# Performance work log

Measured on AMD Instinct MI355X. Metric: run time of the kernel, lower is better.

Reference implementation:

```python
import jax
import jax.numpy as jnp
from jax import lax

D_MODEL = 2048
BATCH = 4
SEQ = 2048
DEPTH = 1

GRID_W = 64
CTX_LEN = 256
HGRN_HEADS = 8
HGRN_HEAD_DIM = 128
HGRN_WIDTH = HGRN_HEADS * HGRN_HEAD_DIM
HGRN_CHUNK = 64
NA_HEADS = 8
NA_HEAD_DIM = 128
NA_WIDTH = NA_HEADS * NA_HEAD_DIM
WIN_R = 8
WIN_C = 16
ROPE_THETA = 10000.0
FFN_HIDDEN = 5632
CONV_W = 3
N_MOD = 6
EPS = 1e-6
IN_COLS = 5 * HGRN_WIDTH + 3 * NA_WIDTH + 2 * D_MODEL


def rmsnorm(x, g):
    xf = x.astype(jnp.float32)
    y = xf * lax.rsqrt(jnp.mean(xf * xf, axis=-1, keepdims=True) + EPS)
    return (y * g.astype(jnp.float32)).astype(x.dtype)


def modulate(h, shift, scale):
    return h * (1.0 + scale) + shift


def split_heads(t, n_heads):
    return t.reshape(t.shape[:-1] + (n_heads, t.shape[-1] // n_heads))


def split_columns(p):
    sizes = (HGRN_WIDTH,) * 5 + (NA_WIDTH,) * 3 + (D_MODEL, D_MODEL)
    outs, off = [], 0
    for s in sizes:
        outs.append(p[..., off:off + s])
        off += s
    return outs


def hgrn2_chunk_scan(q, logf, k, v, s0):
    bsz, L, nh, d = q.shape
    nc = L // HGRN_CHUNK

    def to_chunks(t):
        return t.reshape(bsz, nc, HGRN_CHUNK, nh, d).transpose(1, 0, 3, 2, 4)

    causal = jnp.tril(jnp.ones((HGRN_CHUNK, HGRN_CHUNK), dtype=bool))[:, :, None]

    def step(S, inp):
        qc, gc, kc, vc = inp
        cum = jnp.cumsum(gc, axis=2)
        o_inter = jnp.einsum('bhtk,bhkv->bhtv', qc * jnp.exp(cum), S)
        diff = cum[:, :, :, None, :] - cum[:, :, None, :, :]
        decay = jnp.where(causal, jnp.exp(jnp.where(causal, diff, 0.0)), 0.0)
        scores = jnp.einsum('bhtk,bhsk,bhtsk->bhts', qc, kc, decay)
        o_intra = jnp.einsum('bhts,bhsv->bhtv', scores, vc)
        last = cum[:, :, -1:, :]
        S_new = jnp.exp(last[:, :, 0, :])[..., None] * S + jnp.einsum('bhsk,bhsv->bhkv', kc * jnp.exp(last - cum), vc)
        return S_new, o_inter + o_intra

    s_fin, o = lax.scan(step, s0, (to_chunks(q), to_chunks(logf), to_chunks(k), to_chunks(v)))
    return o.transpose(1, 0, 3, 2, 4).reshape(bsz, L, nh, d), s_fin


def hgrn2_prep(q, f_logit, i_val, lb):
    f = lb + (1.0 - lb) * jax.nn.sigmoid(f_logit.astype(jnp.float32))
    return (split_heads(q.astype(jnp.float32), HGRN_HEADS),
            split_heads(jnp.log(f), HGRN_HEADS),
            split_heads(1.0 - f, HGRN_HEADS),
            split_heads(i_val.astype(jnp.float32), HGRN_HEADS))


def hgrn2_direction(ctx_in, lat_in, lb, reverse):
    ctx_t = hgrn2_prep(ctx_in[0], ctx_in[1], ctx_in[2], lb)
    lat_t = hgrn2_prep(lat_in[0], lat_in[1], lat_in[2], lb)
    if reverse:
        ctx_t = tuple(jnp.flip(t, axis=1) for t in ctx_t)
        lat_t = tuple(jnp.flip(t, axis=1) for t in lat_t)
    bsz = lat_t[0].shape[0]
    s0 = jnp.zeros((bsz, HGRN_HEADS, HGRN_HEAD_DIM, HGRN_HEAD_DIM), jnp.float32)
    o_ctx, s_ctx = hgrn2_chunk_scan(ctx_t[0], ctx_t[1], ctx_t[2], ctx_t[3], s0)
    o_lat, _ = hgrn2_chunk_scan(lat_t[0], lat_t[1], lat_t[2], lat_t[3], s_ctx)
    if reverse:
        o_ctx = jnp.flip(o_ctx, axis=1)
        o_lat = jnp.flip(o_lat, axis=1)
    return o_lat, o_ctx


def hgrn2_readout(o, g, norm_g, dtype):
    on = o * lax.rsqrt(jnp.mean(o * o, axis=-1, keepdims=True) + EPS) * norm_g.astype(jnp.float32)
    y = on.reshape(o.shape[:2] + (HGRN_WIDTH,)) * jax.nn.silu(g.astype(jnp.float32))
    return y.astype(dtype)


def qk_norm(t, g):
    tf = t.astype(jnp.float32)
    return tf * lax.rsqrt(jnp.mean(tf * tf, axis=-1, keepdims=True) + EPS) * g.astype(jnp.float32)


def axial_rope(t):
    L, d = t.shape[1], t.shape[-1]
    pos = jnp.arange(L, dtype=jnp.int32)
    row = (pos // GRID_W).astype(jnp.float32)
    col = (pos % GRID_W).astype(jnp.float32)
    half = d // 2
    nf = half // 2
    inv = ROPE_THETA ** (-jnp.arange(nf, dtype=jnp.float32) / nf)

    def rot(u, p):
        ang = p[:, None] * inv[None, :]
        cos = jnp.cos(ang)[None, :, None, :]
        sin = jnp.sin(ang)[None, :, None, :]
        u1, u2 = u[..., :nf], u[..., nf:]
        return jnp.concatenate([u1 * cos - u2 * sin, u1 * sin + u2 * cos], axis=-1)

    return jnp.concatenate([rot(t[..., :half], row), rot(t[..., half:], col)], axis=-1)


def neighbourhood_attention(q, k, v, k_ctx, v_ctx, rel_bias):
    bsz, L, nh, d = q.shape
    rows = L // GRID_W
    kr = min(WIN_R, rows)
    scale = d ** -0.5
    r = jnp.arange(rows)
    w = jnp.arange(GRID_W)
    row_start = jnp.clip(r - WIN_R // 2, 0, rows - kr)
    row_idx = row_start[:, None] + jnp.arange(kr)[None, :]
    col_start = jnp.clip(w - WIN_C // 2, 0, GRID_W - WIN_C)
    col_in = (w[None, :] >= col_start[:, None]) & (w[None, :] < col_start[:, None] + WIN_C)
    qg = q.reshape(bsz, rows, GRID_W, nh, d)
    kg = k.reshape(bsz, rows, GRID_W, nh, d)[:, row_idx]
    vg = v.reshape(bsz, rows, GRID_W, nh, d)[:, row_idx]
    s_band = jnp.einsum('brchd,brjwhd->bhrcjw', qg, kg).astype(jnp.float32) * scale
    dr = row_idx - r[:, None]
    dc = jnp.clip(w[None, :] - w[:, None], -(WIN_C - 1), WIN_C - 1)
    bias = rel_bias[:, (dr + WIN_R - 1)[:, None, :, None], (dc + WIN_C - 1)[None, :, None, :]]
    s_band = jnp.where(col_in[:, None, :], s_band + bias.astype(jnp.float32)[None], -jnp.inf)
    s_ctx = jnp.einsum('brchd,bnhd->bhrcn', qg, k_ctx).astype(jnp.float32) * scale
    n_band = kr * GRID_W
    s = jnp.concatenate([s_band.reshape(bsz, nh, rows, GRID_W, n_band), s_ctx], axis=-1)
    p = jax.nn.softmax(s, axis=-1)
    p_band = p[..., :n_band].reshape(bsz, nh, rows, GRID_W, kr, GRID_W)
    p_ctx = p[..., n_band:]
    o = jnp.einsum('bhrcjw,brjwhd->brchd', p_band, vg) + jnp.einsum('bhrcn,bnhd->brchd', p_ctx, v_ctx)
    return o.reshape(bsz, L, nh * d)


def context_attention(q, k, v):
    bsz, n, nh, d = q.shape
    s = jnp.einsum('bnhd,bmhd->bhnm', q, k).astype(jnp.float32) * (d ** -0.5)
    p = jax.nn.softmax(s, axis=-1)
    return jnp.einsum('bhnm,bmhd->bnhd', p, v).reshape(bsz, n, nh * d)


def branch_merge(y_a, y_b, gate_a, gate_b, w_a, w_b, w_o):
    z = jax.nn.sigmoid(gate_a) * (y_a @ w_a) + jax.nn.sigmoid(gate_b) * (y_b @ w_b)
    return z @ w_o


def dwconv_centred(u, w, b):
    L = u.shape[1]
    up = jnp.pad(u, ((0, 0), (1, 1), (0, 0)))
    return up[:, 0:L] * w[0] + up[:, 1:L + 1] * w[1] + up[:, 2:L + 2] * w[2] + b


def conv_ffn(h, w1, w3, cw, cb, w2):
    u = dwconv_centred(h @ w1, cw, cb)
    return (jax.nn.silu(u) * (h @ w3)) @ w2


def setup_inputs(seed: int = 0) -> dict:
    key = jax.random.key(seed)
    ks = jax.random.split(key, 24)

    def nrm(k, shape, scale):
        return jax.random.normal(k, shape, jnp.float32) * scale

    return {
        'x': nrm(ks[0], (BATCH, SEQ, D_MODEL), 1.0),
        'c': nrm(ks[1], (BATCH, D_MODEL), 1.0),
        'ctx': nrm(ks[2], (BATCH, CTX_LEN, D_MODEL), 1.0),
        'c_ctx': nrm(ks[3], (D_MODEL,), 1.0),
        'ada_w': nrm(ks[4], (DEPTH, D_MODEL, N_MOD * D_MODEL), D_MODEL ** -0.5),
        'ada_b': nrm(ks[5], (DEPTH, N_MOD * D_MODEL), 0.01),
        'norm1_g': 1.0 + nrm(ks[6], (DEPTH, D_MODEL), 0.02),
        'norm2_g': 1.0 + nrm(ks[7], (DEPTH, D_MODEL), 0.02),
        'w_in': nrm(ks[8], (DEPTH, D_MODEL, IN_COLS), D_MODEL ** -0.5),
        'hgrn_lb_logits': nrm(ks[9], (2, DEPTH + 1, HGRN_WIDTH), 0.5),
        'hgrn_norm_g': 1.0 + nrm(ks[10], (DEPTH, HGRN_HEAD_DIM), 0.02),
        'na_q_norm_g': 1.0 + nrm(ks[11], (DEPTH, NA_HEAD_DIM), 0.02),
        'na_k_norm_g': 1.0 + nrm(ks[12], (DEPTH, NA_HEAD_DIM), 0.02),
        'na_rel_bias': nrm(ks[13], (DEPTH, NA_HEADS, 2 * WIN_R - 1, 2 * WIN_C - 1), 0.1),
        'w_branch_a': nrm(ks[14], (DEPTH, HGRN_WIDTH, D_MODEL), HGRN_WIDTH ** -0.5),
        'w_branch_b': nrm(ks[15], (DEPTH, NA_WIDTH, D_MODEL), NA_WIDTH ** -0.5),
        'w_out': nrm(ks[16], (DEPTH, D_MODEL, D_MODEL), D_MODEL ** -0.5),
        'ffn_w1': nrm(ks[17], (DEPTH, D_MODEL, FFN_HIDDEN), D_MODEL ** -0.5),
        'ffn_w3': nrm(ks[18], (DEPTH, D_MODEL, FFN_HIDDEN), D_MODEL ** -0.5),
        'ffn_conv_w': nrm(ks[19], (DEPTH, CONV_W, FFN_HIDDEN), CONV_W ** -0.5),
        'ffn_conv_b': nrm(ks[20], (DEPTH, FFN_HIDDEN), 0.01),
        'ffn_w2': nrm(ks[21], (DEPTH, FFN_HIDDEN, D_MODEL), FFN_HIDDEN ** -0.5),
    }


def reference(x, c, ctx, c_ctx, ada_w, ada_b, norm1_g, norm2_g, w_in, hgrn_lb_logits, hgrn_norm_g,
              na_q_norm_g, na_k_norm_g, na_rel_bias, w_branch_a, w_branch_b, w_out,
              ffn_w1, ffn_w3, ffn_conv_w, ffn_conv_b, ffn_w2):
    lower_bounds = jnp.cumsum(jax.nn.softmax(hgrn_lb_logits.astype(jnp.float32), axis=1), axis=1)
    xc = ctx
    for l in range(DEPTH):
        last_layer = l == DEPTH - 1
        mod_l = jax.nn.silu(c) @ ada_w[l] + ada_b[l]
        mod_c = jax.nn.silu(c_ctx) @ ada_w[l] + ada_b[l]
        sh1, sc1, g1, sh2, sc2, g2 = [m[:, None, :] for m in jnp.split(mod_l, N_MOD, axis=-1)]
        sh1c, sc1c, g1c, sh2c, sc2c, g2c = jnp.split(mod_c, N_MOD, axis=-1)

        h = modulate(rmsnorm(x, norm1_g[l]), sh1, sc1)
        hc = modulate(rmsnorm(xc, norm1_g[l]), sh1c, sc1c)
        qa, fwa, fba, ia, ga, qn, kn, vn, gta, gtb = split_columns(h @ w_in[l])
        qa_c, fwa_c, fba_c, ia_c, ga_c, qn_c, kn_c, vn_c, gta_c, gtb_c = split_columns(hc @ w_in[l])

        o_lf, o_cf = hgrn2_direction((qa_c, fwa_c, ia_c), (qa, fwa, ia), lower_bounds[0, l], False)
        o_lb, o_cb = hgrn2_direction((qa_c, fba_c, ia_c), (qa, fba, ia), lower_bounds[1, l], True)
        y_a = hgrn2_readout(o_lf + o_lb, ga, hgrn_norm_g[l], x.dtype)

        q_n = axial_rope(qk_norm(split_heads(qn, NA_HEADS), na_q_norm_g[l]))
        k_n = axial_rope(qk_norm(split_heads(kn, NA_HEADS), na_k_norm_g[l]))
        v_n = split_heads(vn, NA_HEADS)
        k_c = qk_norm(split_heads(kn_c, NA_HEADS), na_k_norm_g[l])
        v_c = split_heads(vn_c, NA_HEADS)
        y_b = neighbourhood_attention(q_n, k_n, v_n, k_c, v_c, na_rel_bias[l]).astype(x.dtype)

        x_mid = x + g1 * branch_merge(y_a, y_b, gta, gtb, w_branch_a[l], w_branch_b[l], w_out[l])

        h2 = modulate(rmsnorm(x_mid, norm2_g[l]), sh2, sc2)
        x_new = x_mid + g2 * conv_ffn(h2, ffn_w1[l], ffn_w3[l], ffn_conv_w[l], ffn_conv_b[l], ffn_w2[l])

        if not last_layer:
            y_a_c = hgrn2_readout(o_cf + o_cb, ga_c, hgrn_norm_g[l], x.dtype)
            q_c = qk_norm(split_heads(qn_c, NA_HEADS), na_q_norm_g[l])
# ... rest of the reference not shown
```

## Files before the change

### kernel.hip

```cpp
#include <hip/hip_runtime.h>
#include <cstdio>
#include <cstdint>
#include <cmath>

__device__ __forceinline__ int lane_id() { int l; asm volatile("v_mbcnt_lo_u32_b32 %0, -1, 0\n\tv_mbcnt_hi_u32_b32 %0, -1, %0" : "=v"(l)); return l; }
__device__ __forceinline__ int tid_of(int wave_id) { int t = wave_id * 64 + lane_id(); asm volatile("" : "+v"(t)); return t; }
namespace pg8 {
#define PG8_LAS __attribute__((address_space(3)))
typedef unsigned short bf16_t;
typedef short bf16x8 __attribute__((ext_vector_type(8)));
typedef float f32x4 __attribute__((ext_vector_type(4)));
typedef unsigned u32x4 __attribute__((ext_vector_type(4)));
constexpr int BM = 256, BK = 64, HALF = 128, HTB = HALF * BK * 2  , STAGE_BYTES = 8 * HTB, NXCD = 8, WGM = 8;

__host__ __device__ __forceinline__ int lds_byte(int r, int c) { const int st = (r >> 4) * 2 + (c >> 5), rr = r & 15, cc = c & 31, ob = rr * 64 + cc * 2; return st * 1024 + (ob ^ (((ob >> 9) & 1) << 5)); }
__host__ __device__ __forceinline__ void stage_rc(int b, int& R, int& C) { const int st = b / 1024, sb = b % 1024, swz = sb ^ (((sb >> 9) & 1) << 5); R = (st >> 1) * 16 + swz / 64; C = (st & 1) * 32 + (swz % 64) / 2; }
__host__ __device__ __forceinline__ int perm32(int rho) { const int n = rho >> 4, i = rho & 15; return 8 * (i >> 2) + 4 * n + (i & 3); }

struct Unit { int pm, pn, br; };
struct Gemm { const bf16_t* A; const bf16_t* Bt; int M, N, K; };

struct StaticOrder {
    int nM, nN, nwg, G, c;
    __host__ __device__ void init(int M, int N, int G_, int c_) { nM = M / BM; nN = N / BM; nwg = nM * nN; G = G_; c = c_; }
// ... 269 lines not shown
        if (r < I_A) { transpose_item<false, false>(p.w_a, WA, D_MODEL, (bf16*)(ws + WS_WAT), 0, scr, r, lane); continue; } r -= I_A;
        if (r < I_A) { transpose_item<false, false>(p.w_b, WA, D_MODEL, (bf16*)(ws + WS_WBT), 0, scr, r, lane); continue; } r -= I_A;
        if (r < I_O) { transpose_item<false, false>(p.w_o, D_MODEL, D_MODEL, (bf16*)(ws + WS_WOT), 0, scr, r, lane); continue; } r -= I_O;
        if (r < I_1) { transpose_item<false, true>(p.w1, D_MODEL, FFN, (bf16*)(ws + WS_W13T), 0, scr, r, lane, sh2, b2); continue; } r -= I_1;
        if (r < I_1) { transpose_item<false, true>(p.w3, D_MODEL, FFN, (bf16*)(ws + WS_W13T), 128, scr, r, lane, sh2, b2); continue; } r -= I_1;
        transpose_item<false, false>(p.w2, FFN, D_MODEL, (bf16*)(ws + WS_W2T), 0, scr, r, lane);
    }
}

__device__ __forceinline__ void phase_mod(const Params& p, LAS unsigned char* lds, int vb, int nb) {
    const int tid = tid_of(p.wave_id);
    LAS float* sc = (LAS float*)lds;
    LAS float* red = (LAS float*)(lds + 5 * 2048 * 4);
    for (int i = tid; i < 5 * D_MODEL; i += NTHREADS) { const int r = i / D_MODEL, k = i % D_MODEL; const float v = (r < 4) ? p.c[r * D_MODEL + k] : p.c_ctx[k]; sc[i] = siluf_(v); }
    __syncthreads();
    float* mod = (float*)(p.ws + WS_MOD);
    const int c4 = tid & 15, kp = tid >> 4;
    for (int item = vb; item < IN_COLS / 64; item += nb) {
        const int n0 = item * 64 + c4 * 4;
        f32x4 acc[5];
#pragma unroll
        for (int r = 0; r < 5; ++r) acc[r] = (f32x4){0.f, 0.f, 0.f, 0.f};
#pragma unroll 8
        for (int k = kp; k < D_MODEL; k += 32) {
            const f32x4 w = __builtin_nontemporal_load((const f32x4*)(p.ada_w + (size_t)k * IN_COLS + n0));
#pragma unroll
            for (int r = 0; r < 5; ++r) acc[r] += w * sc[r * D_MODEL + k];
        }
#pragma unroll
        for (int r = 0; r < 5; ++r) *(LAS f32x4*)(red + (kp * 5 + r) * 64 + c4 * 4) = acc[r];
        __syncthreads();
        if (tid < 320) { const int r = tid / 64, cidx = tid % 64; float s = 0.f;
            for (int q = 0; q < 32; ++q) s += red[(q * 5 + r) * 64 + cidx];
            mod[r * IN_COLS + item * 64 + cidx] = s + p.ada_b[item * 64 + cidx]; }
        __syncthreads();
    }
    if (vb == nb - 1) { float* rt = (float*)(p.ws + WS_ROPE);
        for (int i = tid; i < 64 * 32; i += NTHREADS) { const int pos = i >> 5, j = i & 31; const float inv = exp2f(-(float)j * (13.287712379549449f / 32.0f)); float sn, cs; sincosf((float)pos * inv, &sn, &cs); rt[i] = cs; rt[2048 + i] = sn; } }
    if (vb == 0) { float* lb = (float*)(p.ws + WS_LB);
        for (int i = tid; i < 2 * WA; i += NTHREADS) { const int d = i / WA, cc = i % WA; const float l0 = p.lb_logits[d * 2 * WA + cc], l1 = p.lb_logits[d * 2 * WA + WA + cc]; lb[i] = 1.0f / (1.0f + expf(l1 - l0)); } }
}

__device__ __forceinline__ void phase_h(const Params& p, int vb, int nb) {
    const int tid = tid_of(p.wave_id), lane = tid & 63, wave = p.wave_id;
    const float* mod = (const float*)(p.ws + WS_MOD);
    bf16* H = (bf16*)(p.ws + WS_H);
    for (int m = vb * 8 + wave; m < MT; m += nb * 8) {
        const float* xr = (m < ML) ? p.x + (size_t)m * D_MODEL : p.ctx + (size_t)(m - ML) * D_MODEL;
        const int mr = (m < ML) ? (m / SEQ) : 4;
        const float* sh = mod + (size_t)mr * IN_COLS, *scl = sh + D_MODEL;
        f32x4 v[8]; float s = 0.f;
#pragma unroll
        for (int j = 0; j < 8; ++j) { v[j] = *(const f32x4*)(xr + 4 * lane + 256 * j); s += (v[j].x * v[j].x + v[j].y * v[j].y) + (v[j].z * v[j].z + v[j].w * v[j].w); }
        const float rstd = __builtin_amdgcn_rsqf(wave_sum(s) * (1.0f / D_MODEL) + EPS);
#pragma unroll
        for (int j = 0; j < 8; ++j) { const int k = 4 * lane + 256 * j;
            const f32x4 g = *(const f32x4*)(p.norm1_g + k), a = *(const f32x4*)(scl + k), b = *(const f32x4*)(sh + k);
            const f32x4 h = v[j] * rstd * g * (a + 1.0f) + b;
            u32x2 o; o.x = pk2(h.x, h.y); o.y = pk2(h.z, h.w);
            *(u32x2*)(H + (size_t)m * D_MODEL + k) = o; }
    }
}

#define EPI_LOOP_BEGIN \
    _Pragma("unroll") for (int ai = 0; ai < 2; ++ai) _Pragma("unroll") for (int m = 0; m < 4; ++m) { const int row = u.pm * 256 + ai * 128 + wr * 64 + m * 16 + fr; \
    _Pragma("unroll") for (int bj = 0; bj < 2; ++bj) _Pragma("unroll") for (int n = 0; n < 2; ++n) { const int col = u.pn * 256 + bj * 128 + wc * 32 + n * 16 + fq * 4; const f32x4 v = acc[ai][bj][m][n];
#define EPI_LOOP_END } }

struct EpiInProj {
    static constexpr bool PERM = false, AFTER_DRAIN = false;
    unsigned char* ws; LAS unsigned char* lds; const float* qg; const float* kg;
    __device__ __forceinline__ void operator()(const f32x4 (&acc)[2][2][4][2], const pg8::Unit& u, int wr, int wc, int fr, int fq) const {
        const int seg = u.pn >> 2;
        const bool ctxrow = u.pm >= ML / 256;
        const float* lb = (const float*)(ws + WS_LB);
        if (seg == 1 || seg == 2) {
            float* F = (float*)(ws + (seg == 1 ? WS_FW : WS_FB)); const float* lbd = lb + (seg - 1) * WA;
            f32x4 lbv[2][2];
#pragma unroll
            for (int bj = 0; bj < 2; ++bj)
#pragma unroll
                for (int n = 0; n < 2; ++n) lbv[bj][n] = *(const f32x4*)(lbd + u.pn * 256 + bj * 128 + wc * 32 + n * 16 + fq * 4 - seg * WA);
            EPI_LOOP_BEGIN
                const int c = col - seg * WA; const f32x4 l = lbv[bj][n]; f32x4 o;
                o.x = __logf(l.x + (1.0f - l.x) * sigmoidf_(v.x)); o.y = __logf(l.y + (1.0f - l.y) * sigmoidf_(v.y));
                o.z = __logf(l.z + (1.0f - l.z) * sigmoidf_(v.z)); o.w = __logf(l.w + (1.0f - l.w) * sigmoidf_(v.w));
                *(f32x4*)(F + (size_t)row * WA + c) = o;
            EPI_LOOP_END
        } else if (seg == 7) {
            bf16* VT = (bf16*)(ws + WS_VN);
            EPI_LOOP_BEGIN
                const int c = col - 7 * WA; const int hh = c >> 7, d = c & 127;
                int bb, tok; if (row < ML) { bb = row / SEQ; tok = row % SEQ; } else { bb = (row - ML) / CTX; tok = SEQ + (row - ML) % CTX; }
                bf16* o = VT + ((size_t)(bb * NHEAD + hh) * HD + d) * VT_PITCH + tok;
                o[0] = (bf16)f2bf(v.x); o[VT_PITCH] = (bf16)f2bf(v.y); o[2 * VT_PITCH] = (bf16)f2bf(v.z); o[3 * VT_PITCH] = (bf16)f2bf(v.w);
            EPI_LOOP_END
        } else if (seg == 5 || seg == 6) {
            if (ctxrow && seg == 5) return;
            LAS float* ssq = (LAS float*)(lds + 131072);
            const float* gn = (seg == 5) ? qg : kg; const float* rt = (const float*)(ws + WS_ROPE);
            bf16* O = (bf16*)(ws + (seg == 5 ? WS_QN : WS_KN));
#pragma unroll
            for (int ai = 0; ai < 2; ++ai)
#pragma unroll
                for (int m = 0; m < 4; ++m)
// ... 35 lines not shown
                const int c = col - seg * WA; u32x2 o; o.x = pk2(siluf_(v.x), siluf_(v.y)); o.y = pk2(siluf_(v.z), siluf_(v.w));
                *(u32x2*)(O + (size_t)row * WA + c) = o;
            EPI_LOOP_END
        } else {
            if (ctxrow) return;
            const bool isa = seg < 10;
            bf16* O = (bf16*)(ws + (isa ? WS_GTA : WS_GTB)); const int cbase = isa ? 8 * WA : 10 * WA;
            EPI_LOOP_BEGIN
                const int c = col - cbase; u32x2 o; o.x = pk2(sigmoidf_(v.x), sigmoidf_(v.y)); o.y = pk2(sigmoidf_(v.z), sigmoidf_(v.w));
                *(u32x2*)(O + (size_t)row * D_MODEL + c) = o;
            EPI_LOOP_END
        }
    }
};

constexpr int CTX_UNITS = (MC / 256) * 20;
struct InProjOrder : pg8::StaticOrder {
    __device__ bool next(int i, pg8::Unit& u) const {
        if (pg8::StaticOrder::next(i, u)) return true;
        const long L = (long)i * G + c - nwg; if (L < 0 || L >= CTX_UNITS) return false;
        const int t = (int)L, j = t % 20; u.pm = ML / 256 + t / 20; u.pn = (j < 12) ? 4 + j : 12 + j; u.br = 0; return true; }
};
struct MergeOrder : pg8::StaticOrder {
    const bf16* A1; const bf16* B1;
    __device__ bool next(int i, pg8::Unit& u) const { if (!pg8::StaticOrder::next(i >> 1, u)) return false; u.br = i & 1; return true; }
    __device__ __forceinline__ const char* a_base(const pg8::Gemm& g, const pg8::Unit& u, size_t tstep) const { return (const char*)(u.br ? A1 : g.A) + (size_t)u.pm * tstep; }
    __device__ __forceinline__ const char* b_base(const pg8::Gemm& g, const pg8::Unit& u, size_t tstep) const { return (const char*)(u.br ? B1 : g.Bt) + (size_t)u.pn * tstep; }
};
#define EPI_BATCH_BEGIN _Pragma("unroll") for (int ai = 0; ai < 2; ++ai) _Pragma("unroll") for (int mh = 0; mh < 4; mh += 2) {
#define EPI_BATCH_END }
#define EPI_VEC_LOOP _Pragma("unroll") for (int m2 = 0; m2 < 2; ++m2) _Pragma("unroll") for (int bj = 0; bj < 2; ++bj) _Pragma("unroll") for (int n = 0; n < 2; ++n)
#define EPI_VEC_IDX const int m = mh + m2, vi = (m2 * 2 + bj) * 2 + n; const int row = u.pm * 256 + ai * 128 + wr * 64 + m * 16 + fr, col = u.pn * 256 + bj * 128 + wc * 32 + n * 16 + fq * 4; (void)vi
#define EPI_WVEC_LOOP _Pragma("unroll") for (int m2 = 0; m2 < 2; ++m2) _Pragma("unroll") for (int bj = 0; bj < 2; ++bj)
#define EPI_WVEC_IDX const int m = mh + m2, wi = m2 * 2 + bj; const int row = u.pm * 256 + ai * 128 + wr * 64 + m * 16 + fr, col = u.pn * 256 + bj * 128 + wc * 32 + fq * 8; (void)wi
struct EpiMerge {
    static constexpr bool PERM = true, AFTER_DRAIN = false;
    unsigned char* ws; float* tmp;
    __device__ __forceinline__ void operator()(const f32x4 (&acc)[2][2][4][2], const pg8::Unit& u, int wr, int wc, int fr, int fq) const {
        if (u.br == 0) {
            const bf16* G = (const bf16*)(ws + WS_GTA);
            EPI_BATCH_BEGIN
                u32x4 gv[4];
                EPI_WVEC_LOOP { EPI_WVEC_IDX; gv[wi] = *(const u32x4*)(G + (size_t)row * D_MODEL + col); }
                EPI_WVEC_LOOP { EPI_WVEC_IDX; const u32x4 g = gv[wi]; const f32x4 v0 = acc[ai][bj][m][0], v1 = acc[ai][bj][m][1];
                    f32x4 o0, o1; o0.x = bflo(g.x) * v0.x; o0.y = bfhi(g.x) * v0.y; o0.z = bflo(g.y) * v0.z; o0.w = bfhi(g.y) * v0.w;
                    o1.x = bflo(g.z) * v1.x; o1.y = bfhi(g.z) * v1.y; o1.z = bflo(g.w) * v1.z; o1.w = bfhi(g.w) * v1.w;
                    *(f32x4*)(tmp + (size_t)row * D_MODEL + col) = o0; *(f32x4*)(tmp + (size_t)row * D_MODEL + col + 4) = o1; }
            EPI_BATCH_END
        } else {
            const bf16* G = (const bf16*)(ws + WS_GTB); bf16* Z = (bf16*)(ws + WS_Z);
            EPI_BATCH_BEGIN
                u32x4 gv[4]; f32x4 tv[4][2];
                EPI_WVEC_LOOP { EPI_WVEC_IDX; gv[wi] = *(const u32x4*)(G + (size_t)row * D_MODEL + col); tv[wi][0] = *(const f32x4*)(tmp + (size_t)row * D_MODEL + col); tv[wi][1] = *(const f32x4*)(tmp + (size_t)row * D_MODEL + col + 4); }
                EPI_WVEC_LOOP { EPI_WVEC_IDX; const u32x4 g = gv[wi]; const f32x4 t0 = tv[wi][0], t1 = tv[wi][1], v0 = acc[ai][bj][m][0], v1 = acc[ai][bj][m][1];
                    u32x4 o; o.x = pk2(t0.x + bflo(g.x) * v0.x, t0.y + bfhi(g.x) * v0.y); o.y = pk2(t0.z + bflo(g.y) * v0.z, t0.w + bfhi(g.y) * v0.w);
                    o.z = pk2(t1.x + bflo(g.z) * v1.x, t1.y + bfhi(g.z) * v1.y); o.w = pk2(t1.z + bflo(g.w) * v1.z, t1.w + bfhi(g.w) * v1.w);
                    *(u32x4*)(Z + (size_t)row * D_MODEL + col) = o; }
            EPI_BATCH_END
        }
    }
};
struct EpiOutProj {
    static constexpr bool PERM = true, AFTER_DRAIN = false;
    unsigned char* ws; const float* x; const float* norm2_g; float* out;
    __device__ __forceinline__ void operator()(const f32x4 (&acc)[2][2][4][2], const pg8::Unit& u, int wr, int wc, int fr, int fq) const {
        const float* mod = (const float*)(ws + WS_MOD); bf16* XMG = (bf16*)(ws + WS_XMG); float* rowsq = (float*)(ws + WS_ROWSQ);
        const int b = (u.pm * 256) / SEQ;
        const float* g1 = mod + (size_t)b * IN_COLS + 2 * D_MODEL, *sc2 = mod + (size_t)b * IN_COLS + 4 * D_MODEL;
        f32x4 cg[2][2], ch[2][2];
#pragma unroll
        for (int bj = 0; bj < 2; ++bj)
#pragma unroll
            for (int n = 0; n < 2; ++n) { const int col = u.pn * 256 + bj * 128 + wc * 32 + fq * 8 + 4 * n; cg[bj][n] = *(const f32x4*)(g1 + col); ch[bj][n] = *(const f32x4*)(norm2_g + col) * (*(const f32x4*)(sc2 + col) + 1.0f); }
        EPI_BATCH_BEGIN
            f32x4 xv[4][2];
            EPI_WVEC_LOOP { EPI_WVEC_IDX; xv[wi][0] = *(const f32x4*)(x + (size_t)row * D_MODEL + col); xv[wi][1] = *(const f32x4*)(x + (size_t)row * D_MODEL + col + 4); }
            float ss[2] = {0.f, 0.f};
            EPI_WVEC_LOOP { EPI_WVEC_IDX; const f32x4 xm0 = xv[wi][0] + cg[bj][0] * acc[ai][bj][m][0], xm1 = xv[wi][1] + cg[bj][1] * acc[ai][bj][m][1];
                *(f32x4*)(out + (size_t)row * D_MODEL + col) = xm0; *(f32x4*)(out + (size_t)row * D_MODEL + col + 4) = xm1;
                ss[m2] += ((xm0.x * xm0.x + xm0.y * xm0.y) + (xm0.z * xm0.z + xm0.w * xm0.w)) + ((xm1.x * xm1.x + xm1.y * xm1.y) + (xm1.z * xm1.z + xm1.w * xm1.w));
                const f32x4 h0 = xm0 * ch[bj][0], h1 = xm1 * ch[bj][1];
                u32x4 o; o.x = pk2(h0.x, h0.y); o.y = pk2(h0.z, h0.w); o.z = pk2(h1.x, h1.y); o.w = pk2(h1.z, h1.w);
                *(u32x4*)(XMG + (size_t)row * D_MODEL + col) = o; }
#pragma unroll
            for (int m2 = 0; m2 < 2; ++m2) { float t = ss[m2]; t += __shfl_xor(t, 16); t += __shfl_xor(t, 32);
                if (fq == 0) atomicAdd(rowsq + u.pm * 256 + ai * 128 + wr * 64 + (mh + m2) * 16 + fr, t); }
        EPI_BATCH_END
    }
};
__device__ __forceinline__ float dpp_ror1(float v) { return __builtin_bit_cast(float, __builtin_amdgcn_update_dpp(0, __builtin_bit_cast(int, v), 0x121, 0xf, 0xf, false)); }
__device__ __forceinline__ float dpp_rol1(float v) { return __builtin_bit_cast(float, __builtin_amdgcn_update_dpp(0, __builtin_bit_cast(int, v), 0x12f, 0xf, 0xf, false)); }
__device__ __forceinline__ f32x4 ror1_4(const f32x4 v) { return (f32x4){dpp_ror1(v.x), dpp_ror1(v.y), dpp_ror1(v.z), dpp_ror1(v.w)}; }
__device__ __forceinline__ f32x4 rol1_4(const f32x4 v) { return (f32x4){dpp_rol1(v.x), dpp_rol1(v.y), dpp_rol1(v.z), dpp_rol1(v.w)}; }
struct EpiFfnUp {
    static constexpr bool PERM = true, AFTER_DRAIN = false;
    unsigned char* ws; LAS unsigned char* lds; const float* cw; const float* cb;
    __device__ __forceinline__ void operator()(const f32x4 (&acc_c)[2][2][4][2], const pg8::Unit& u, int wr, int wc, int fr, int fq) const {
        f32x4 (&acc)[2][2][4][2] = const_cast<f32x4 (&)[2][2][4][2]>(acc_c);
        asm volatile("" : "+v"(fr), "+v"(fq));
        const float* rowsq = (const float*)(ws + WS_ROWSQ); bf16* ACT = (bf16*)(ws + WS_ACT); float* HALO = (float*)(ws + WS_HALO) + (size_t)u.pm * 6 * FFN;
        const int b = (u.pm * 256) / SEQ; const float* bias2 = (const float*)(ws + WS_BIAS2) + (size_t)b * 2 * FFN + u.pn * 256;
        const int cl = wc * 32 + fq * 8, ch0 = u.pn * 128 + cl;
        LAS float* X = (LAS float*)(lds + 131072);
#pragma unroll
        for (int ai = 0; ai < 2; ++ai)
#pragma unroll
            for (int m = 0; m < 4; ++m) { const int row = u.pm * 256 + ai * 128 + wr * 64 + m * 16 + fr;
                const float rstd = __builtin_amdgcn_rsqf(rowsq[row] * (1.0f / D_MODEL) + EPS);
#pragma unroll
                for (int bj = 0; bj < 2; ++bj)
#pragma unroll
                    for (int n = 0; n < 2; ++n) acc[ai][bj][m][n] = acc[ai][bj][m][n] * rstd + *(const f32x4*)(bias2 + bj * 128 + cl + 4 * n); }
#pragma unroll
        for (int ai = 0; ai < 2; ++ai) { const int bi = 2 * ai + wr;
            if (fr == 0) {
#pragma unroll
                for (int n = 0; n < 2; ++n) *(LAS f32x4*)(X + (bi * 2 + 0) * 128 + cl + 4 * n) = acc[ai][0][0][n]; }
            if (fr == 15) {
#pragma unroll
                for (int n = 0; n < 2; ++n) *(LAS f32x4*)(X + (bi * 2 + 1) * 128 + cl + 4 * n) = acc[ai][0][3][n]; } }
        asm volatile("s_waitcnt lgkmcnt(0)" ::: "memory"); __builtin_amdgcn_s_barrier(); asm volatile("" ::: "memory");
        if (wr == 0 && fr < 2) {
#pragma unroll
            for (int n = 0; n < 2; ++n) { *(f32x4*)(HALO + (size_t)fr * FFN + ch0 + 4 * n) = acc[0][0][0][n]; if (fr == 0) *(f32x4*)(HALO + (size_t)4 * FFN + ch0 + 4 * n) = acc[0][1][0][n]; } }
        if (wr == 1 && fr >= 14) {
#pragma unroll
            for (int n = 0; n < 2; ++n) { *(f32x4*)(HALO + (size_t)(fr - 12) * FFN + ch0 + 4 * n) = acc[1][0][3][n]; if (fr == 15) *(f32x4*)(HALO + (size_t)5 * FFN + ch0 + 4 * n) = acc[1][1][3][n]; } }
        f32x4 w0[2], w1[2], w2[2], cbv[2];
#pragma unroll
        for (int n = 0; n < 2; ++n) { w0[n] = *(const f32x4*)(cw + ch0 + 4 * n); w1[n] = *(const f32x4*)(cw + FFN + ch0 + 4 * n); w2[n] = *(const f32x4*)(cw + 2 * FFN + ch0 + 4 * n); cbv[n] = *(const f32x4*)(cb + ch0 + 4 * n); }
#pragma unroll
        for (int ai = 0; ai < 2; ++ai) { const int bi = 2 * ai + wr;
#pragma unroll
            for (int m = 0; m < 4; ++m) { u32x4 o;
#pragma unroll
                for (int n = 0; n < 2; ++n) { const f32x4 cur = acc[ai][0][m][n];
                    f32x4 pu, nd;
                    if (m > 0) pu = ror1_4(acc[ai][0][m > 0 ? m - 1 : 0][n]); else pu = (bi > 0) ? *(const LAS f32x4*)(X + ((bi - 1) * 2 + 1) * 128 + cl + 4 * n) : (f32x4){0.f, 0.f, 0.f, 0.f};
                    if (m < 3) nd = rol1_4(acc[ai][0][m < 3 ? m + 1 : 3][n]); else nd = (bi < 3) ? *(const LAS f32x4*)(X + ((bi + 1) * 2 + 0) * 128 + cl + 4 * n) : (f32x4){0.f, 0.f, 0.f, 0.f};
                    const f32x4 ps = ror1_4(cur), ns = rol1_4(cur);
                    const f32x4 prev = (fr > 0) ? ps : pu, next = (fr < 15) ? ns : nd;
                    const f32x4 uu = w0[n] * prev + w1[n] * cur + w2[n] * next + cbv[n]; const f32x4 gt = acc[ai][1][m][n];
                    f32x4 r; r.x = siluf_(uu.x) * gt.x; r.y = siluf_(uu.y) * gt.y; r.z = siluf_(uu.z) * gt.z; r.w = siluf_(uu.w) * gt.w;
                    if (n == 0) { o.x = pk2(r.x, r.y); o.y = pk2(r.z, r.w); } else { o.z = pk2(r.x, r.y); o.w = pk2(r.z, r.w); } }
                const int rl = ai * 128 + wr * 64 + m * 16 + fr;
                if (rl != 0 && rl != 255) *(u32x4*)(ACT + (size_t)(u.pm * 256 + rl) * FFN + ch0) = o; } }
    }
};
__device__ __forceinline__ void halo_fix(const Params& p, int pm, int tid) {
    const float* HB = (const float*)(p.ws + WS_HALO); const float* H = HB + (size_t)pm * 6 * FFN; bf16* ACT = (bf16*)(p.ws + WS_ACT);
    for (int ch = tid; ch < FFN; ch += NTHREADS) {
        const float w0 = p.conv_w[ch], w1 = p.conv_w[FFN + ch], w2 = p.conv_w[2 * FFN + ch], cbv = p.conv_b[ch];
        const float pv = (pm & 7) ? HB[((size_t)(pm - 1) * 6 + 3) * FFN + ch] : 0.f; const float nx = ((pm & 7) != 7) ? HB[((size_t)(pm + 1) * 6 + 0) * FFN + ch] : 0.f;
        const float ut = w0 * pv + w1 * H[ch] + w2 * H[FFN + ch] + cbv; const float ub = w0 * H[2 * FFN + ch] + w1 * H[3 * FFN + ch] + w2 * nx + cbv;
        ACT[(size_t)(pm * 256) * FFN + ch] = (bf16)f2bf(siluf_(ut) * H[4 * FFN + ch]); ACT[(size_t)(pm * 256 + 255) * FFN + ch] = (bf16)f2bf(siluf_(ub) * H[5 * FFN + ch]);
    }
}
struct EpiFfnDown {
    static constexpr bool PERM = true, AFTER_DRAIN = false;
    unsigned char* ws; float* out;
    __device__ __forceinline__ void operator()(const f32x4 (&acc)[2][2][4][2], const pg8::Unit& u, int wr, int wc, int fr, int fq) const {
        const float* mod = (const float*)(ws + WS_MOD); const int b = (u.pm * 256) / SEQ; const float* g2 = mod + (size_t)b * IN_COLS + 5 * D_MODEL;
        f32x4 cg[2][2];
#pragma unroll
        for (int bj = 0; bj < 2; ++bj)
#pragma unroll
            for (int n = 0; n < 2; ++n) cg[bj][n] = *(const f32x4*)(g2 + u.pn * 256 + bj * 128 + wc * 32 + fq * 8 + 4 * n);
        EPI_BATCH_BEGIN
            f32x4 xv[4][2];
            EPI_WVEC_LOOP { EPI_WVEC_IDX; xv[wi][0] = *(const f32x4*)(out + (size_t)row * D_MODEL + col); xv[wi][1] = *(const f32x4*)(out + (size_t)row * D_MODEL + col + 4); }
            EPI_WVEC_LOOP { EPI_WVEC_IDX; *(f32x4*)(out + (size_t)row * D_MODEL + col) = xv[wi][0] + cg[bj][0] * acc[ai][bj][m][0]; *(f32x4*)(out + (size_t)row * D_MODEL + col + 4) = xv[wi][1] + cg[bj][1] * acc[ai][bj][m][1]; }
        EPI_BATCH_END
    }
};

#define XB_TMO      128
#define XB_XCNT(j)  (256  + 64 * (j))
#define XB_XSUB(j)  (1280 + 64 * (j))
#define XB_XGEN(j)  (2304 + 64 * (j))
#define XB_TOP      3328
#define XB_TOPGEN   3392
#define XCD_BAR_WORDS 3456
#define XB_SPIN_CAP (1u << 18)

__device__ __forceinline__ unsigned xb_ld(unsigned* p)              { return __hip_atomic_load(p, __ATOMIC_RELAXED, __HIP_MEMORY_SCOPE_AGENT); }
__device__ __forceinline__ unsigned xb_add(unsigned* p, unsigned v) { return __hip_atomic_fetch_add(p, v, __ATOMIC_RELAXED, __HIP_MEMORY_SCOPE_AGENT); }
__device__ __forceinline__ unsigned xb_xcc_id() { return (unsigned)__builtin_amdgcn_s_getreg((3 << 11) | 20) & 0xFu; }
#define XB_SPIN(cond, bar) do { unsigned _sp = 0; while (cond) { __builtin_amdgcn_s_sleep(1); \
    if ((++_sp & 255u) == 0u) { if (xb_ld(&(bar)[XB_TMO])) break; if (_sp > XB_SPIN_CAP) { atomicAdd(&(bar)[XB_TMO], 1u); break; } } } } while (0)

struct XcdBarrier {
    unsigned* bar; unsigned x; int wave;
    volatile LAS unsigned* st;
};

__device__ __forceinline__ XcdBarrier xcd_barrier_post(unsigned* bar, volatile LAS unsigned* st, int wave_id) {
    XcdBarrier b; b.bar = bar; b.x = xb_xcc_id(); b.st = st; b.wave = wave_id;
    if (wave_id == 0 && lane_id() == 0) (void)xb_add(&bar[XB_XCNT(b.x)], 1u);
    return b;
}
__device__ __forceinline__ void xcd_barrier_complete(unsigned* bar, unsigned x, unsigned& nloc, unsigned& nx) {
    const unsigned G = gridDim.x * gridDim.y * gridDim.z;
    unsigned sum, cnt, mine, sp = 0u;
    for (;;) {
        sum = 0u; cnt = 0u; mine = 0u;
// ... 443 lines not shown
    const int wave_id = __builtin_amdgcn_readfirstlane((int)(threadIdx.x >> 6));
    extern __shared__ __attribute__((aligned(16))) unsigned char lds_raw[];
    LAS unsigned char* lds = (LAS unsigned char*)lds_raw;
    const int nb = gridDim.x;
    const int vb = (nb % 8 == 0) ? ((int)(blockIdx.x % 8) * (nb / 8) + (int)(blockIdx.x / 8)) : (int)blockIdx.x;
    const int bx = blockIdx.x;
    volatile LAS unsigned* misc = (volatile LAS unsigned*)(lds + LDS_MISC_OFF);
    if (wave_id == 0) misc[lane_id()] = 0u;
    __syncthreads();
    XcdBarrier bar = xcd_barrier_post((unsigned*)(p_in.ws + WS_BAR), misc + 8, wave_id);
#define GRID_BAR() xcd_barrier(bar)

    { LOAD_P(); phase_mod(p, lds, vb, nb); __syncthreads(); phase_wconv_in(p, lds, vb * 8 + wave_id, nb * 8); }
    GRID_BAR();
    { LOAD_P(); phase_h(p, vb, nb); }
    GRID_BAR();
    { LOAD_P(); pg8::Gemm g{(const bf16*)(ws + WS_H), (const bf16*)(ws + WS_WINT), MT, IN_COLS, D_MODEL}; InProjOrder S; S.init(ML, IN_COLS, nb, bx);
      EpiInProj E{ws, lds, p.q_norm_g, p.k_norm_g}; pg8::gemm_phase<EpiInProj, InProjOrder, true, true>(lds, g, S, E, wave_id);
      const int nfree = nb - CTX_UNITS;
      if (nfree >= 64) { if (bx >= CTX_UNITS) phase_wconv_rest(p, lds, (bx - CTX_UNITS) * 8 + wave_id, nfree * 8); }
      else phase_wconv_rest(p, lds, bx * 8 + wave_id, nb * 8); }
    GRID_BAR();
    { LOAD_P(); hgrn_prep(p, lds, vb, nb); }
    GRID_BAR();
    { LOAD_P();
      if (bx < 2 * BATCH * NHEAD) hgrn_scan(p, lds, bx);
      __syncthreads();
      phase_attn(p, lds); }
    GRID_BAR();
    { LOAD_P(); phase_readout(p, vb, nb); }
    GRID_BAR();
    { LOAD_P(); pg8::Gemm g{(const bf16*)p.out + (size_t)2 * ML * WA, (const bf16*)(ws + WS_WAT), ML, D_MODEL, WA};
      MergeOrder S; S.init(ML, D_MODEL, nb, bx); S.A1 = (const bf16*)p.out + (size_t)3 * ML * WA; S.B1 = (const bf16*)(ws + WS_WBT);
      EpiMerge E{ws, (float*)(ws + WS_T1)}; pg8::gemm_phase<EpiMerge, MergeOrder, true, true>(lds, g, S, E, wave_id); }
    GRID_BAR();
    { LOAD_P(); pg8::Gemm g{(const bf16*)(ws + WS_Z), (const bf16*)(ws + WS_WOT), ML, D_MODEL, D_MODEL}; pg8::StaticOrder S; S.init(ML, D_MODEL, nb, bx);
      EpiOutProj E{ws, p.x, p.norm2_g, p.out}; pg8::gemm_phase<EpiOutProj, pg8::StaticOrder, true, true>(lds, g, S, E, wave_id); }
    GRID_BAR();
    { LOAD_P(); pg8::Gemm g{(const bf16*)(ws + WS_XMG), (const bf16*)(ws + WS_W13T), ML, 2 * FFN, D_MODEL}; pg8::StaticOrder S; S.init(ML, 2 * FFN, nb, bx);
      EpiFfnUp E{ws, lds, p.conv_w, p.conv_b}; pg8::gemm_phase<EpiFfnUp, pg8::StaticOrder, true, true>(lds, g, S, E, wave_id); }
    GRID_BAR();
    { LOAD_P(); { pg8::StaticOrder S0; S0.init(ML, D_MODEL, nb, bx); pg8::Unit u0; const int tid = tid_of(wave_id); for (int i = 0; S0.next(i, u0); ++i) halo_fix(p, u0.pm, tid); }
      asm volatile("s_waitcnt vmcnt(0)" ::: "memory"); __syncthreads();
      pg8::Gemm g{(const bf16*)(ws + WS_ACT), (const bf16*)(ws + WS_W2T), ML, D_MODEL, FFN}; pg8::StaticOrder S; S.init(ML, D_MODEL, nb, bx);
      EpiFfnDown E{ws, p.out}; pg8::gemm_phase<EpiFfnDown, pg8::StaticOrder, true, true>(lds, g, S, E, wave_id); }
#undef GRID_BAR
}

extern "C" void kernel_launch(void* const* d_in, const int* in_sizes, int n_in, void* d_out, int out_size, void* d_ws, size_t ws_size, hipStream_t stream) {
    static int grid = 0;
    if (grid == 0) {
        if (n_in != 22 || ws_size < WS_END || out_size != ML * D_MODEL) { fprintf(stderr, "kernel_launch: bad inputs (n_in %d, out %d, ws %zu, need %zu)\n", n_in, out_size, ws_size, (size_t)WS_END); grid = -1; return; }
        int dev = 0, cus = 0, per_cu = 0;
        if (hipGetDevice(&dev) != hipSuccess || hipDeviceGetAttribute(&cus, hipDeviceAttributeMultiprocessorCount, dev) != hipSuccess) { grid = -1; return; }
        if (hipFuncSetAttribute((const void*)mega_fwd, hipFuncAttributeMaxDynamicSharedMemorySize, LDS_BYTES) != hipSuccess) { fprintf(stderr, "kernel_launch: hipFuncSetAttribute failed\n"); grid = -1; return; }
        if (hipOccupancyMaxActiveBlocksPerMultiprocessor(&per_cu, (const void*)mega_fwd, NTHREADS, LDS_BYTES) != hipSuccess || per_cu < 1) { fprintf(stderr, "kernel_launch: occupancy query says %d blocks/CU\n", per_cu); (void)hipGetLastError(); grid = -1; return; }
        grid = cus;
        fprintf(stderr, "kernel_launch: grid %d (cus %d, occupancy %d/CU)\n", grid, cus, per_cu);
    }
    if (grid < 0) return;
    Params p{};
    const float** f = (const float**)&p;
    for (int i = 0; i < 22; ++i) f[i] = (const float*)d_in[i];
    p.out = (float*)d_out; p.ws = (unsigned char*)d_ws;
    (void)hipMemsetAsync((char*)d_ws + WS_CTL, 0, CTL_ZERO_BYTES, stream);
    hipLaunchKernelGGL(mega_fwd, dim3(grid), dim3(NTHREADS), LDS_BYTES, stream, p);
}
// ... 1 lines not shown
```

Baseline: 1.300 ms.

## Stream GEMM epilogues with bf16 merge temp, prefetching, and prefolded norm2 scale

The branch-merge temporary is now stored in bf16 instead of fp32, which halves its write and read traffic between the two merge-GEMM passes but adds an extra bf16 rounding of the intermediate sum. The merge and FFN-down epilogues are rewritten to issue global loads for the next row batch before computing the current one, and use 32-bit offsets computed once. The norm2 gain is folded into the sc2 modulation vector when the adaLN table is built, so the out-projection epilogue no longer multiplies it per tile. Lane-derived row and column indices are recomputed from the lane id inside each epilogue, likely to reduce register pressure.

```diff
diff --git a/kernel.hip b/kernel.hip
--- a/kernel.hip
+++ b/kernel.hip
@@ -325,7 +325,9 @@
         __syncthreads();
         if (tid < 320) { const int r = tid / 64, cidx = tid % 64; float s = 0.f;
             for (int q = 0; q < 32; ++q) s += red[(q * 5 + r) * 64 + cidx];
-            mod[r * IN_COLS + item * 64 + cidx] = s + p.ada_b[item * 64 + cidx]; }
+            const int gc = item * 64 + cidx; float v = s + p.ada_b[gc];
+            if (gc >= 4 * D_MODEL && gc < 5 * D_MODEL) v = p.norm2_g[gc - 4 * D_MODEL] * (1.0f + v);
+            mod[r * IN_COLS + gc] = v; }
         __syncthreads();
     }
     if (vb == nb - 1) { float* rt = (float*)(p.ws + WS_ROPE);
@@ -364,6 +366,7 @@
     static constexpr bool PERM = false, AFTER_DRAIN = false;
     unsigned char* ws; LAS unsigned char* lds; const float* qg; const float* kg;
     __device__ __forceinline__ void operator()(const f32x4 (&acc)[2][2][4][2], const pg8::Unit& u, int wr, int wc, int fr, int fq) const {
+        { const int l_ = lane_id(); fr = l_ & 15; fq = l_ >> 4; }
         const int seg = u.pn >> 2;
         const bool ctxrow = u.pm >= ML / 256;
         const float* lb = (const float*)(ws + WS_LB);
@@ -465,31 +468,35 @@
 #define EPI_VEC_LOOP _Pragma("unroll") for (int m2 = 0; m2 < 2; ++m2) _Pragma("unroll") for (int bj = 0; bj < 2; ++bj) _Pragma("unroll") for (int n = 0; n < 2; ++n)
 #define EPI_VEC_IDX const int m = mh + m2, vi = (m2 * 2 + bj) * 2 + n; const int row = u.pm * 256 + ai * 128 + wr * 64 + m * 16 + fr, col = u.pn * 256 + bj * 128 + wc * 32 + n * 16 + fq * 4; (void)vi
 #define EPI_WVEC_LOOP _Pragma("unroll") for (int m2 = 0; m2 < 2; ++m2) _Pragma("unroll") for (int bj = 0; bj < 2; ++bj)
-#define EPI_WVEC_IDX const int m = mh + m2, wi = m2 * 2 + bj; const int row = u.pm * 256 + ai * 128 + wr * 64 + m * 16 + fr, col = u.pn * 256 + bj * 128 + wc * 32 + fq * 8; (void)wi
+#define EPI_WVEC_IDX const int m = mh + m2, wi = m2 * 2 + bj; const int row = u.pm * 256 + ai * 128 + wr * 64 + m * 16 + fr, col = u.pn * 256 + bj * 128 + wc * 32 + fq * 8; const unsigned off = (unsigned)(row * D_MODEL + col); (void)wi; (void)off
+#define EPI_PIPE_IDX(b_) const int ai = (b_) >> 1, mh = 2 * ((b_) & 1); (void)ai; (void)mh
 struct EpiMerge {
     static constexpr bool PERM = true, AFTER_DRAIN = false;
-    unsigned char* ws; float* tmp;
+    unsigned char* ws; bf16* tmp;
     __device__ __forceinline__ void operator()(const f32x4 (&acc)[2][2][4][2], const pg8::Unit& u, int wr, int wc, int fr, int fq) const {
+        { const int l_ = lane_id(); fr = l_ & 15; fq = l_ >> 4; }
         if (u.br == 0) {
             const bf16* G = (const bf16*)(ws + WS_GTA);
-            EPI_BATCH_BEGIN
-                u32x4 gv[4];
-                EPI_WVEC_LOOP { EPI_WVEC_IDX; gv[wi] = *(const u32x4*)(G + (size_t)row * D_MODEL + col); }
-                EPI_WVEC_LOOP { EPI_WVEC_IDX; const u32x4 g = gv[wi]; const f32x4 v0 = acc[ai][bj][m][0], v1 = acc[ai][bj][m][1];
-                    f32x4 o0, o1; o0.x = bflo(g.x) * v0.x; o0.y = bfhi(g.x) * v0.y; o0.z = bflo(g.y) * v0.z; o0.w = bfhi(g.y) * v0.w;
-                    o1.x = bflo(g.z) * v1.x; o1.y = bfhi(g.z) * v1.y; o1.z = bflo(g.w) * v1.z; o1.w = bfhi(g.w) * v1.w;
-                    *(f32x4*)(tmp + (size_t)row * D_MODEL + col) = o0; *(f32x4*)(tmp + (size_t)row * D_MODEL + col + 4) = o1; }
-            EPI_BATCH_END
+            u32x4 gv[4][4];
+#pragma unroll
+            for (int b = 0; b < 4; ++b) { EPI_PIPE_IDX(b); EPI_WVEC_LOOP { EPI_WVEC_IDX; gv[b][wi] = *(const u32x4*)(G + off); } }
+#pragma unroll
+            for (int b = 0; b < 4; ++b) { EPI_PIPE_IDX(b); EPI_WVEC_LOOP { EPI_WVEC_IDX; const u32x4 g = gv[b][wi]; const f32x4 v0 = acc[ai][bj][m][0], v1 = acc[ai][bj][m][1];
+                    u32x4 o; o.x = pk2(bflo(g.x) * v0.x, bfhi(g.x) * v0.y); o.y = pk2(bflo(g.y) * v0.z, bfhi(g.y) * v0.w);
+                    o.z = pk2(bflo(g.z) * v1.x, bfhi(g.z) * v1.y); o.w = pk2(bflo(g.w) * v1.z, bfhi(g.w) * v1.w);
+                    *(u32x4*)(tmp + off) = o; } }
         } else {
             const bf16* G = (const bf16*)(ws + WS_GTB); bf16* Z = (bf16*)(ws + WS_Z);
-            EPI_BATCH_BEGIN
-                u32x4 gv[4]; f32x4 tv[4][2];
-                EPI_WVEC_LOOP { EPI_WVEC_IDX; gv[wi] = *(const u32x4*)(G + (size_t)row * D_MODEL + col); tv[wi][0] = *(const f32x4*)(tmp + (size_t)row * D_MODEL + col); tv[wi][1] = *(const f32x4*)(tmp + (size_t)row * D_MODEL + col + 4); }
-                EPI_WVEC_LOOP { EPI_WVEC_IDX; const u32x4 g = gv[wi]; const f32x4 t0 = tv[wi][0], t1 = tv[wi][1], v0 = acc[ai][bj][m][0], v1 = acc[ai][bj][m][1];
-                    u32x4 o; o.x = pk2(t0.x + bflo(g.x) * v0.x, t0.y + bfhi(g.x) * v0.y); o.y = pk2(t0.z + bflo(g.y) * v0.z, t0.w + bfhi(g.y) * v0.w);
-                    o.z = pk2(t1.x + bflo(g.z) * v1.x, t1.y + bfhi(g.z) * v1.y); o.w = pk2(t1.z + bflo(g.w) * v1.z, t1.w + bfhi(g.w) * v1.w);
-                    *(u32x4*)(Z + (size_t)row * D_MODEL + col) = o; }
-            EPI_BATCH_END
+            u32x4 gv[2][4], tv[2][4];
+            { EPI_PIPE_IDX(0); EPI_WVEC_LOOP { EPI_WVEC_IDX; gv[0][wi] = *(const u32x4*)(G + off); tv[0][wi] = *(const u32x4*)(tmp + off); } }
+#pragma unroll
+            for (int b = 0; b < 4; ++b) {
+                if (b < 3) { EPI_PIPE_IDX(b + 1); EPI_WVEC_LOOP { EPI_WVEC_IDX; gv[(b + 1) & 1][wi] = *(const u32x4*)(G + off); tv[(b + 1) & 1][wi] = *(const u32x4*)(tmp + off); } }
+                { EPI_PIPE_IDX(b); EPI_WVEC_LOOP { EPI_WVEC_IDX; const u32x4 g = gv[b & 1][wi], t = tv[b & 1][wi]; const f32x4 v0 = acc[ai][bj][m][0], v1 = acc[ai][bj][m][1];
+                    u32x4 o; o.x = pk2(bflo(t.x) + bflo(g.x) * v0.x, bfhi(t.x) + bfhi(g.x) * v0.y); o.y = pk2(bflo(t.y) + bflo(g.y) * v0.z, bfhi(t.y) + bfhi(g.y) * v0.w);
+                    o.z = pk2(bflo(t.z) + bflo(g.z) * v1.x, bfhi(t.z) + bfhi(g.z) * v1.y); o.w = pk2(bflo(t.w) + bflo(g.w) * v1.z, bfhi(t.w) + bfhi(g.w) * v1.w);
+                    *(u32x4*)(Z + off) = o; } }
+            }
         }
     }
 };
@@ -497,28 +504,40 @@
     static constexpr bool PERM = true, AFTER_DRAIN = false;
     unsigned char* ws; const float* x; const float* norm2_g; float* out;
     __device__ __forceinline__ void operator()(const f32x4 (&acc)[2][2][4][2], const pg8::Unit& u, int wr, int wc, int fr, int fq) const {
+        { const int l_ = lane_id(); fr = l_ & 15; fq = l_ >> 4; }
         const float* mod = (const float*)(ws + WS_MOD); bf16* XMG = (bf16*)(ws + WS_XMG); float* rowsq = (float*)(ws + WS_ROWSQ);
-        const int b = (u.pm * 256) / SEQ;
-        const float* g1 = mod + (size_t)b * IN_COLS + 2 * D_MODEL, *sc2 = mod + (size_t)b * IN_COLS + 4 * D_MODEL;
-        f32x4 cg[2][2], ch[2][2];
-#pragma unroll
-        for (int bj = 0; bj < 2; ++bj)
-#pragma unroll
-            for (int n = 0; n < 2; ++n) { const int col = u.pn * 256 + bj * 128 + wc * 32 + fq * 8 + 4 * n; cg[bj][n] = *(const f32x4*)(g1 + col); ch[bj][n] = *(const f32x4*)(norm2_g + col) * (*(const f32x4*)(sc2 + col) + 1.0f); }
-        EPI_BATCH_BEGIN
-            f32x4 xv[4][2];
-            EPI_WVEC_LOOP { EPI_WVEC_IDX; xv[wi][0] = *(const f32x4*)(x + (size_t)row * D_MODEL + col); xv[wi][1] = *(const f32x4*)(x + (size_t)row * D_MODEL + col + 4); }
-            float ss[2] = {0.f, 0.f};
-            EPI_WVEC_LOOP { EPI_WVEC_IDX; const f32x4 xm0 = xv[wi][0] + cg[bj][0] * acc[ai][bj][m][0], xm1 = xv[wi][1] + cg[bj][1] * acc[ai][bj][m][1];
-                *(f32x4*)(out + (size_t)row * D_MODEL + col) = xm0; *(f32x4*)(out + (size_t)row * D_MODEL + col + 4) = xm1;
-                ss[m2] += ((xm0.x * xm0.x + xm0.y * xm0.y) + (xm0.z * xm0.z + xm0.w * xm0.w)) + ((xm1.x * xm1.x + xm1.y * xm1.y) + (xm1.z * xm1.z + xm1.w * xm1.w));
-                const f32x4 h0 = xm0 * ch[bj][0], h1 = xm1 * ch[bj][1];
-                u32x4 o; o.x = pk2(h0.x, h0.y); o.y = pk2(h0.z, h0.w); o.z = pk2(h1.x, h1.y); o.w = pk2(h1.z, h1.w);
-                *(u32x4*)(XMG + (size_t)row * D_MODEL + col) = o; }
-#pragma unroll
-            for (int m2 = 0; m2 < 2; ++m2) { float t = ss[m2]; t += __shfl_xor(t, 16); t += __shfl_xor(t, 32);
-                if (fq == 0) atomicAdd(rowsq + u.pm * 256 + ai * 128 + wr * 64 + (mh + m2) * 16 + fr, t); }
-        EPI_BATCH_END
+        const int bb = (u.pm * 256) / SEQ;
+        const float* g1 = mod + (size_t)bb * IN_COLS + 2 * D_MODEL, *sc2 = mod + (size_t)bb * IN_COLS + 4 * D_MODEL;
+        float ss[2][4];
+#pragma unroll
+        for (int ai = 0; ai < 2; ++ai)
+#pragma unroll
+            for (int m = 0; m < 4; ++m) ss[ai][m] = 0.f;
+#pragma unroll
+        for (int bj = 0; bj < 2; ++bj) {
+            const int col = u.pn * 256 + bj * 128 + wc * 32 + fq * 8;
+            const f32x4 cg0 = *(const f32x4*)(g1 + col), cg1 = *(const f32x4*)(g1 + col + 4), ch0 = *(const f32x4*)(sc2 + col), ch1 = *(const f32x4*)(sc2 + col + 4);
+            f32x4 xv[2][4][2];
+#pragma unroll
+            for (int ai = 0; ai < 2; ++ai)
+#pragma unroll
+                for (int m = 0; m < 4; ++m) { const unsigned off = (unsigned)((u.pm * 256 + ai * 128 + wr * 64 + m * 16 + fr) * D_MODEL + col); xv[ai][m][0] = *(const f32x4*)((const char*)x + off * 4u); xv[ai][m][1] = *(const f32x4*)((const char*)x + off * 4u + 16); }
+#pragma unroll
+            for (int ai = 0; ai < 2; ++ai)
+#pragma unroll
+                for (int m = 0; m < 4; ++m) { const unsigned off = (unsigned)((u.pm * 256 + ai * 128 + wr * 64 + m * 16 + fr) * D_MODEL + col);
+                    const f32x4 xm0 = xv[ai][m][0] + cg0 * acc[ai][bj][m][0], xm1 = xv[ai][m][1] + cg1 * acc[ai][bj][m][1];
+                    *(f32x4*)((char*)out + off * 4u) = xm0; *(f32x4*)((char*)out + off * 4u + 16) = xm1;
+                    ss[ai][m] += ((xm0.x * xm0.x + xm0.y * xm0.y) + (xm0.z * xm0.z + xm0.w * xm0.w)) + ((xm1.x * xm1.x + xm1.y * xm1.y) + (xm1.z * xm1.z + xm1.w * xm1.w));
+                    const f32x4 h0 = xm0 * ch0, h1 = xm1 * ch1;
+                    u32x4 o; o.x = pk2(h0.x, h0.y); o.y = pk2(h0.z, h0.w); o.z = pk2(h1.x, h1.y); o.w = pk2(h1.z, h1.w);
+                    *(u32x4*)((char*)XMG + off * 2u) = o; }
+        }
+#pragma unroll
+        for (int ai = 0; ai < 2; ++ai)
+#pragma unroll
+            for (int m = 0; m < 4; ++m) { float t = ss[ai][m]; t += __shfl_xor(t, 16); t += __shfl_xor(t, 32);
+                if (fq == 0) atomicAdd(rowsq + u.pm * 256 + ai * 128 + wr * 64 + m * 16 + fr, t); }
     }
 };
 __device__ __forceinline__ float dpp_ror1(float v) { return __builtin_bit_cast(float, __builtin_amdgcn_update_dpp(0, __builtin_bit_cast(int, v), 0x121, 0xf, 0xf, false)); }
@@ -530,7 +549,7 @@
     unsigned char* ws; LAS unsigned char* lds; const float* cw; const float* cb;
     __device__ __forceinline__ void operator()(const f32x4 (&acc_c)[2][2][4][2], const pg8::Unit& u, int wr, int wc, int fr, int fq) const {
         f32x4 (&acc)[2][2][4][2] = const_cast<f32x4 (&)[2][2][4][2]>(acc_c);
-        asm volatile("" : "+v"(fr), "+v"(fq));
+        { const int l_ = lane_id(); fr = l_ & 15; fq = l_ >> 4; }
         const float* rowsq = (const float*)(ws + WS_ROWSQ); bf16* ACT = (bf16*)(ws + WS_ACT); float* HALO = (float*)(ws + WS_HALO) + (size_t)u.pm * 6 * FFN;
         const int b = (u.pm * 256) / SEQ; const float* bias2 = (const float*)(ws + WS_BIAS2) + (size_t)b * 2 * FFN + u.pn * 256;
         const int cl = wc * 32 + fq * 8, ch0 = u.pn * 128 + cl;
@@ -593,17 +612,21 @@
     static constexpr bool PERM = true, AFTER_DRAIN = false;
     unsigned char* ws; float* out;
     __device__ __forceinline__ void operator()(const f32x4 (&acc)[2][2][4][2], const pg8::Unit& u, int wr, int wc, int fr, int fq) const {
-        const float* mod = (const float*)(ws + WS_MOD); const int b = (u.pm * 256) / SEQ; const float* g2 = mod + (size_t)b * IN_COLS + 5 * D_MODEL;
+        { const int l_ = lane_id(); fr = l_ & 15; fq = l_ >> 4; }
+        const float* mod = (const float*)(ws + WS_MOD); const int bb = (u.pm * 256) / SEQ; const float* g2 = mod + (size_t)bb * IN_COLS + 5 * D_MODEL;
         f32x4 cg[2][2];
 #pragma unroll
         for (int bj = 0; bj < 2; ++bj)
 #pragma unroll
             for (int n = 0; n < 2; ++n) cg[bj][n] = *(const f32x4*)(g2 + u.pn * 256 + bj * 128 + wc * 32 + fq * 8 + 4 * n);
-        EPI_BATCH_BEGIN
-            f32x4 xv[4][2];
-            EPI_WVEC_LOOP { EPI_WVEC_IDX; xv[wi][0] = *(const f32x4*)(out + (size_t)row * D_MODEL + col); xv[wi][1] = *(const f32x4*)(out + (size_t)row * D_MODEL + col + 4); }
-            EPI_WVEC_LOOP { EPI_WVEC_IDX; *(f32x4*)(out + (size_t)row * D_MODEL + col) = xv[wi][0] + cg[bj][0] * acc[ai][bj][m][0]; *(f32x4*)(out + (size_t)row * D_MODEL + col + 4) = xv[wi][1] + cg[bj][1] * acc[ai][bj][m][1]; }
-        EPI_BATCH_END
+        f32x4 xv[2][4][2];
+        { EPI_PIPE_IDX(0); EPI_WVEC_LOOP { EPI_WVEC_IDX; xv[0][wi][0] = *(const f32x4*)(out + off); xv[0][wi][1] = *(const f32x4*)(out + off + 4); } }
+#pragma unroll
+        for (int b = 0; b < 4; ++b) {
+            if (b < 3) { EPI_PIPE_IDX(b + 1); EPI_WVEC_LOOP { EPI_WVEC_IDX; xv[(b + 1) & 1][wi][0] = *(const f32x4*)(out + off); xv[(b + 1) & 1][wi][1] = *(const f32x4*)(out + off + 4); } }
+            EPI_PIPE_IDX(b);
+            EPI_WVEC_LOOP { EPI_WVEC_IDX; *(f32x4*)(out + off) = xv[b & 1][wi][0] + cg[bj][0] * acc[ai][bj][m][0]; *(f32x4*)(out + off + 4) = xv[b & 1][wi][1] + cg[bj][1] * acc[ai][bj][m][1]; }
+        }
     }
 };
 
@@ -1113,7 +1136,7 @@
     GRID_BAR();
     { LOAD_P(); pg8::Gemm g{(const bf16*)p.out + (size_t)2 * ML * WA, (const bf16*)(ws + WS_WAT), ML, D_MODEL, WA};
       MergeOrder S; S.init(ML, D_MODEL, nb, bx); S.A1 = (const bf16*)p.out + (size_t)3 * ML * WA; S.B1 = (const bf16*)(ws + WS_WBT);
-      EpiMerge E{ws, (float*)(ws + WS_T1)}; pg8::gemm_phase<EpiMerge, MergeOrder, true, true>(lds, g, S, E, wave_id); }
+      EpiMerge E{ws, (bf16*)(ws + WS_T1)}; pg8::gemm_phase<EpiMerge, MergeOrder, true, true>(lds, g, S, E, wave_id); }
     GRID_BAR();
     { LOAD_P(); pg8::Gemm g{(const bf16*)(ws + WS_Z), (const bf16*)(ws + WS_WOT), ML, D_MODEL, D_MODEL}; pg8::StaticOrder S; S.init(ML, D_MODEL, nb, bx);
       EpiOutProj E{ws, p.x, p.norm2_g, p.out}; pg8::gemm_phase<EpiOutProj, pg8::StaticOrder, true, true>(lds, g, S, E, wave_id); }
```

Result: no change. 1.290 ms, median of 2 (-0.7%).
